# Kernel optimization log

Hardware: AMD Instinct MI355X
Metric: run time of the kernel (lower is better)

## Reference

```python
"""Hybrid streaming-encoder block: macaron SwiGLU pair around two parallel token mixers
(stick-breaking attention and forgetting attention) merged by per-channel sigmoid gates.

Inputs:  x (BATCH, SEQ, D_MODEL) float32 plus per-layer parameters stacked on a leading DEPTH axis.
Output:  (BATCH, SEQ, D_MODEL) float32.

Per layer:
  x = x + 1/2 * SwiGLU_1(RMSNorm(x))
  h = RMSNorm(x)
  [q_a,k_a,v_a | q_b,k_b,v_b | f_b] = h @ W_in          (one combined projection)
  y_a = StickBreakingAttn(q_a,k_a,v_a)                   (strictly causal, s < t)
  y_b = ForgettingAttn(q_b,k_b,v_b, f_b)                 (causal, s <= t)
  g_a, g_b = sigmoid(h @ W_gate + b_gate)                (per-channel, D_MODEL each)
  x = x + (g_a * (y_a @ W_up_a) + g_b * (y_b @ W_up_b)) @ W_out
  x = x + 1/2 * SwiGLU_2(RMSNorm(x))
Final RMSNorm.
Both mixers are per-frame causal, which is strictly inside the CHUNK-causal constraint.
"""
import jax, jax.numpy as jnp
from jax import lax
import numpy as np

D_MODEL = 1024
BATCH = 8
SEQ = 2048
DEPTH = 1

Q_BLOCK = 128
HEAD_DIM = 64
N_HEADS_SB = 8
N_HEADS_FOX = 8
WIDTH_SB = N_HEADS_SB * HEAD_DIM
WIDTH_FOX = N_HEADS_FOX * HEAD_DIM
IN_COLS = 3 * WIDTH_SB + 3 * WIDTH_FOX + N_HEADS_FOX
D_FF = 2816
RMS_EPS = 1e-6
ATTN_SCALE = HEAD_DIM ** -0.5
FORGET_BIAS_MEAN = 2.0


def rms_norm(x, g):
    xf = x.astype(jnp.float32)
    y = xf * lax.rsqrt(jnp.mean(xf * xf, axis=-1, keepdims=True) + RMS_EPS)
    return (y * g.astype(jnp.float32)).astype(x.dtype)


def swiglu(h, w_gate, w_up, w_down):
    return (jax.nn.silu(h @ w_gate) * (h @ w_up)) @ w_down


def split_heads(t, n_heads):
    b, s, _ = t.shape
    return t.reshape(b, s, n_heads, HEAD_DIM).transpose(0, 2, 1, 3)


def merge_heads(t):
    b, h, s, d = t.shape
    return t.transpose(0, 2, 1, 3).reshape(b, s, h * d)


def stick_breaking_attention(q, k, v):
    """q,k,v: (B,H,S,dh). A[t,s] = beta[t,s] * prod_{s<j<t} (1 - beta[t,j]), s < t."""
    seq = q.shape[2]
    outs = []
    for i in range(seq // Q_BLOCK):
        q0 = i * Q_BLOCK
        k_end = q0 + Q_BLOCK
        z = jnp.einsum('bhqd,bhkd->bhqk', q[:, :, q0:k_end], k[:, :, :k_end]).astype(jnp.float32) * ATTN_SCALE
        t_pos = q0 + jnp.arange(Q_BLOCK)[:, None]
        s_pos = jnp.arange(k_end)[None, :]
        strict = s_pos < t_pos
        log_not_beta = jnp.where(strict, jax.nn.log_sigmoid(-z), 0.0)
        between = lax.cumsum(log_not_beta, axis=3, reverse=True) - log_not_beta
        weights = jnp.where(strict, jnp.exp(jax.nn.log_sigmoid(z) + between), 0.0)
        outs.append(jnp.einsum('bhqk,bhkd->bhqd', weights.astype(v.dtype), v[:, :, :k_end]))
    return jnp.concatenate(outs, axis=2)


def forgetting_attention(q, k, v, log_f_cum):
    """q,k,v: (B,H,S,dh); log_f_cum: (B,H,S) inclusive cumsum of log forget gates (float32).
    logit[t,s] = q_t.k_s/sqrt(d) + sum_{s<j<=t} log f_j, softmax over s <= t."""
    seq = q.shape[2]
    outs = []
    for i in range(seq // Q_BLOCK):
        q0 = i * Q_BLOCK
        k_end = q0 + Q_BLOCK
        logits = jnp.einsum('bhqd,bhkd->bhqk', q[:, :, q0:k_end], k[:, :, :k_end]).astype(jnp.float32) * ATTN_SCALE
        logits = logits + log_f_cum[:, :, q0:k_end, None] - log_f_cum[:, :, None, :k_end]
        t_pos = q0 + jnp.arange(Q_BLOCK)[:, None]
        s_pos = jnp.arange(k_end)[None, :]
        logits = jnp.where(s_pos <= t_pos, logits, -jnp.inf)
        probs = jax.nn.softmax(logits, axis=-1)
        outs.append(jnp.einsum('bhqk,bhkd->bhqd', probs.astype(v.dtype), v[:, :, :k_end]))
    return jnp.concatenate(outs, axis=2)


def setup_inputs(seed: int = 0) -> dict:
    key = jax.random.key(seed)
    ks = jax.random.split(key, 20)
    f32 = jnp.float32

    def dense(k, fan_in, fan_out):
        return jax.random.normal(k, (DEPTH, fan_in, fan_out), f32) * fan_in ** -0.5

    def gain(k, shape):
        return 1.0 + 0.02 * jax.random.normal(k, shape, f32)

    return {
        'x': jax.random.normal(ks[0], (BATCH, SEQ, D_MODEL), f32),
        'norm_ffn1': gain(ks[1], (DEPTH, D_MODEL)),
        'w_ffn1_gate': dense(ks[2], D_MODEL, D_FF),
        'w_ffn1_up': dense(ks[3], D_MODEL, D_FF),
        'w_ffn1_down': dense(ks[4], D_FF, D_MODEL),
        'norm_mix': gain(ks[5], (DEPTH, D_MODEL)),
        'w_in': dense(ks[6], D_MODEL, IN_COLS),
        'b_forget': FORGET_BIAS_MEAN + 0.1 * jax.random.normal(ks[7], (DEPTH, N_HEADS_FOX), f32),
        'w_gate': dense(ks[8], D_MODEL, 2 * D_MODEL),
        'b_gate': 0.02 * jax.random.normal(ks[9], (DEPTH, 2 * D_MODEL), f32),
        'w_up_a': dense(ks[10], WIDTH_SB, D_MODEL),
        'w_up_b': dense(ks[11], WIDTH_FOX, D_MODEL),
        'w_out': dense(ks[12], D_MODEL, D_MODEL),
        'norm_ffn2': gain(ks[13], (DEPTH, D_MODEL)),
        'w_ffn2_gate': dense(ks[14], D_MODEL, D_FF),
        'w_ffn2_up': dense(ks[15], D_MODEL, D_FF),
        'w_ffn2_down': dense(ks[16], D_FF, D_MODEL),
        'norm_final': gain(ks[17], (D_MODEL,)),
    }


def reference(x, norm_ffn1, w_ffn1_gate, w_ffn1_up, w_ffn1_down, norm_mix, w_in, b_forget,
              w_gate, b_gate, w_up_a, w_up_b, w_out, norm_ffn2, w_ffn2_gate, w_ffn2_up,
              w_ffn2_down, norm_final):
    splits = np.cumsum([WIDTH_SB, WIDTH_SB, WIDTH_SB, WIDTH_FOX, WIDTH_FOX, WIDTH_FOX]).tolist()
    for l in range(DEPTH):
        x = x + 0.5 * swiglu(rms_norm(x, norm_ffn1[l]), w_ffn1_gate[l], w_ffn1_up[l], w_ffn1_down[l])

        h = rms_norm(x, norm_mix[l])
        proj = h @ w_in[l]
        q_a, k_a, v_a, q_b, k_b, v_b, f_logit = jnp.split(proj, splits, axis=-1)

        y_a = merge_heads(stick_breaking_attention(
            split_heads(q_a, N_HEADS_SB), split_heads(k_a, N_HEADS_SB), split_heads(v_a, N_HEADS_SB)))

        log_f = jax.nn.log_sigmoid((f_logit + b_forget[l]).astype(jnp.float32))
        log_f_cum = jnp.cumsum(log_f, axis=1).transpose(0, 2, 1)
        y_b = merge_heads(forgetting_attention(
            split_heads(q_b, N_HEADS_FOX), split_heads(k_b, N_HEADS_FOX), split_heads(v_b, N_HEADS_FOX),
            log_f_cum))

        gates = jax.nn.sigmoid(h @ w_gate[l] + b_gate[l])
        g_a, g_b = jnp.split(gates, 2, axis=-1)
        mixed = g_a * (y_a @ w_up_a[l]) + g_b * (y_b @ w_up_b[l])
        x = x + mixed @ w_out[l]

        x = x + 0.5 * swiglu(rms_norm(x, norm_ffn2[l]), w_ffn2_gate[l], w_ffn2_up[l], w_ffn2_down[l])
    return rms_norm(x, norm_final)
```

## Files before the change

### kernel.hip

```cpp
#include <hip/hip_runtime.h>
#include <hip/hip_cooperative_groups.h>
#include <cstdio>
#include <cstdint>
#include <cmath>
namespace pg8 {
#define PG8_LAS __attribute__((address_space(3)))
typedef unsigned short bf16_t;
typedef short bf16x8 __attribute__((ext_vector_type(8)));
typedef float f32x4 __attribute__((ext_vector_type(4)));
typedef unsigned u32x4 __attribute__((ext_vector_type(4)));
constexpr int BM = 256, BK = 64, HALF = 128, HTB = HALF * BK * 2  , STAGE_BYTES = 8 * HTB, NXCD = 8, WGM = 8;

__host__ __device__ __forceinline__ int lds_byte(int r, int c) { const int st = (r >> 4) * 2 + (c >> 5), rr = r & 15, cc = c & 31, ob = rr * 64 + cc * 2; return st * 1024 + (ob ^ (((ob >> 9) & 1) << 5)); }
__host__ __device__ __forceinline__ void stage_rc(int b, int& R, int& C) { const int st = b / 1024, sb = b % 1024, swz = sb ^ (((sb >> 9) & 1) << 5); R = (st >> 1) * 16 + swz / 64; C = (st & 1) * 32 + (swz % 64) / 2; }
__host__ __device__ __forceinline__ int perm32(int rho) { const int n = rho >> 4, i = rho & 15; return 8 * (i >> 2) + 4 * n + (i & 3); }

struct Unit { int pm, pn; };
struct Gemm { const bf16_t* A; const bf16_t* Bt; int M, N, K, lda, grp_tiles, grp_cols; };

struct StaticOrder {
    int nM, nN, nwg, G, c;
    __host__ __device__ void init(int M, int N, int G_, int c_) { nM = M / BM; nN = N / BM; nwg = nM * nN; G = G_; c = c_; }
    __host__ __device__ bool next(int i, Unit& u) const {
        const long L = (long)i * G + c; if (L >= nwg) return false;
        int wgid = (int)L; { const int q = nwg / NXCD, r = nwg % NXCD, xcd = wgid % NXCD, off = wgid / NXCD; wgid = (xcd < r ? xcd * (q + 1) : r * (q + 1) + (xcd - r) * q) + off; }
        const int nig = WGM * nN, gid = wgid / nig, fm = gid * WGM, gsz = (nM - fm) < WGM ? (nM - fm) : WGM;
        u.pm = fm + ((wgid % nig) % gsz); u.pn = (wgid % nig) / gsz; return true;
    }
    __device__ __forceinline__ void a_ready(const Unit&) const {}
    __device__ __forceinline__ void done(const Unit&) const {}
};

typedef float f32x2_t __attribute__((ext_vector_type(2))); typedef __bf16 bf16x2_t __attribute__((ext_vector_type(2)));
__device__ __forceinline__ unsigned cvt_pk_bf16(float lo, float hi) { f32x2_t v = {lo, hi}; bf16x2_t b = __builtin_convertvector(v, bf16x2_t); return __builtin_bit_cast(unsigned, b); }
constexpr float LOG2E = 1.4426950408889634f;
__device__ __forceinline__ float sigmoid_f(float v) { return __builtin_amdgcn_rcpf(1.0f + __builtin_amdgcn_exp2f(-v * LOG2E)); }
__device__ __forceinline__ u32x4 pack8(const f32x4 a, const f32x4 b) { u32x4 w; w.x = cvt_pk_bf16(a[0], a[1]); w.y = cvt_pk_bf16(a[2], a[3]); w.z = cvt_pk_bf16(b[0], b[1]); w.w = cvt_pk_bf16(b[2], b[3]); return w; }

struct EpiSwiGLU {
    static constexpr bool PERM = true, AFTER_DRAIN = false;
    bf16_t* O; int ldc;
    __device__ __forceinline__ void operator()(const f32x4 (&acc)[2][2][4][2], const Unit& u, int wr, int wc, int fr, int fq) const {
        const int row0 = u.pm * BM + wr * 64 + fr, col0 = u.pn * HALF + wc * 32 + 8 * fq;
#pragma unroll
        for (int ai = 0; ai < 2; ++ai)
#pragma unroll
            for (int m = 0; m < 4; ++m) { bf16_t* rowp = O + (size_t)(row0 + ai * HALF + m * 16) * ldc + col0;
                f32x4 v[2];
#pragma unroll
                for (int n = 0; n < 2; ++n) { const f32x4 g = acc[ai][0][m][n], up = acc[ai][1][m][n];
#pragma unroll
                    for (int e = 0; e < 4; ++e) v[n][e] = g[e] * sigmoid_f(g[e]) * up[e]; }
                *(u32x4*)rowp = pack8(v[0], v[1]); }
    }
};
struct EpiResF32 {
    static constexpr bool PERM = false, AFTER_DRAIN = false;
    float* X; int ldc; float scale;
    __device__ __forceinline__ void operator()(const f32x4 (&acc)[2][2][4][2], const Unit& u, int wr, int wc, int fr, int fq) const {
        const int row0 = u.pm * BM + wr * 64 + fr, col0 = u.pn * BM + wc * 32 + 4 * fq;
#pragma unroll
        for (int ai = 0; ai < 2; ++ai)
#pragma unroll
            for (int m = 0; m < 4; ++m) { float* rowp = X + (size_t)(row0 + ai * HALF + m * 16) * ldc + col0;
#pragma unroll
                for (int bj = 0; bj < 2; ++bj)
#pragma unroll
                    for (int n = 0; n < 2; ++n) { f32x4* p = (f32x4*)(rowp + bj * HALF + n * 16); *p = *p + acc[ai][bj][m][n] * scale; } }
    }
};
struct EpiQKVG {
    static constexpr bool PERM = true, AFTER_DRAIN = false;
    bf16_t* QKV; bf16_t* G; const float* bgate; float c2;
    __device__ __forceinline__ void operator()(const f32x4 (&acc)[2][2][4][2], const Unit& u, int wr, int wc, int fr, int fq) const {
        const int row0 = u.pm * BM + wr * 64 + fr;
        if (u.pn < 12) {
            const float sc = (u.pn < 2 || (u.pn >= 6 && u.pn < 8)) ? c2 : 1.0f;
            const int col0 = u.pn * BM + wc * 32 + 8 * fq;
#pragma unroll
            for (int ai = 0; ai < 2; ++ai)
#pragma unroll
                for (int m = 0; m < 4; ++m) { bf16_t* rowp = QKV + (size_t)(row0 + ai * HALF + m * 16) * 3072 + col0;
#pragma unroll
                    for (int bj = 0; bj < 2; ++bj) *(u32x4*)(rowp + bj * HALF) = pack8(acc[ai][bj][m][0] * sc, acc[ai][bj][m][1] * sc); }
        } else {
            const int col0 = (u.pn - 12) * BM + wc * 32 + 8 * fq;
            f32x4 bv[2][2];
#pragma unroll
            for (int bj = 0; bj < 2; ++bj)
#pragma unroll
                for (int n = 0; n < 2; ++n) bv[bj][n] = *(const f32x4*)(bgate + col0 + bj * HALF + 4 * n);
#pragma unroll
            for (int ai = 0; ai < 2; ++ai)
#pragma unroll
                for (int m = 0; m < 4; ++m) { bf16_t* rowp = G + (size_t)(row0 + ai * HALF + m * 16) * 2048 + col0;
#pragma unroll
                    for (int bj = 0; bj < 2; ++bj) { f32x4 v[2];
#pragma unroll
                        for (int n = 0; n < 2; ++n) { const f32x4 t = acc[ai][bj][m][n] + bv[bj][n];
#pragma unroll
                            for (int e = 0; e < 4; ++e) v[n][e] = sigmoid_f(t[e]); }
                        *(u32x4*)(rowp + bj * HALF) = pack8(v[0], v[1]); } }
        }
    }
};
struct EpiGateMul {
    static constexpr bool PERM = true, AFTER_DRAIN = false;
    bf16_t* U; const bf16_t* G; int ldc;
    __device__ __forceinline__ void operator()(const f32x4 (&acc)[2][2][4][2], const Unit& u, int wr, int wc, int fr, int fq) const {
        const int row0 = u.pm * BM + wr * 64 + fr, col0 = u.pn * BM + wc * 32 + 8 * fq;
#pragma unroll
        for (int ai = 0; ai < 2; ++ai)
#pragma unroll
            for (int m = 0; m < 4; ++m) { const size_t off = (size_t)(row0 + ai * HALF + m * 16) * ldc + col0;
#pragma unroll
                for (int bj = 0; bj < 2; ++bj) { const u32x4 gw = *(const u32x4*)(G + off + bj * HALF);
                    f32x4 g0, g1;
                    g0[0] = __uint_as_float(gw.x << 16); g0[1] = __uint_as_float(gw.x & 0xffff0000u); g0[2] = __uint_as_float(gw.y << 16); g0[3] = __uint_as_float(gw.y & 0xffff0000u);
                    g1[0] = __uint_as_float(gw.z << 16); g1[1] = __uint_as_float(gw.z & 0xffff0000u); g1[2] = __uint_as_float(gw.w << 16); g1[3] = __uint_as_float(gw.w & 0xffff0000u);
                    *(u32x4*)(U + off + bj * HALF) = pack8(acc[ai][bj][m][0] * g0, acc[ai][bj][m][1] * g1); } }
    }
};

template <class Epi, class Sched, bool ALIGN_EPI = false, bool SP2 = false>
__device__ __forceinline__ void gemm_phase(PG8_LAS unsigned char* lds, const Gemm g, const Sched& S, const Epi& E) {
    const int tid = threadIdx.x, wid = __builtin_amdgcn_readfirstlane(tid >> 6), lane = tid & 63, wr = wid >> 2, wc = wid & 3, fr = lane & 15, fq = lane >> 4;
    const int K = g.K, nt = K / BK;
    unsigned voffA[2], voffB[2];
#pragma unroll
    for (int i = 0; i < 2; ++i) { int R, C; stage_rc(tid * 16 + i * 8192, R, C); const int Rb = Epi::PERM ? ((R & ~31) + perm32(R & 31)) : R;
        voffA[i] = (unsigned)(R * g.lda + C) * 2u; voffB[i] = (unsigned)(Rb * K + C) * 2u; }
    const size_t kstep = (size_t)(BK * 2);
    const size_t hstepA = (size_t)HALF * g.lda * 2, hstepB = (size_t)HALF * K * 2;
    const size_t tstepA = 2 * hstepA, tstepB = 2 * hstepB;
    const unsigned ldsw = (unsigned)wid * 1024u;
    const int aoff = lds_byte(wr * 64 + fr, fq * 8), boff = lds_byte(wc * 32 + fr, fq * 8);
#define PG8_SA(b, h) (((b) * 2 + (h)) * HTB)
#define PG8_SB(b, h) ((4 + (b) * 2 + (h)) * HTB)
#define PG8_STAGE(bufoff, gbase, voff) do { _Pragma("unroll") for (int _i = 0; _i < 2; ++_i) \
        __builtin_amdgcn_global_load_lds((const unsigned*)((const char*)(gbase) + (voff)[_i]), (PG8_LAS unsigned*)(lds + (bufoff) + ldsw + _i * 8192), 16, 0, 0); } while (0)
#define PG8_LDA(dst, b, h) do { _Pragma("unroll") for (int m = 0; m < 4; ++m) _Pragma("unroll") for (int k = 0; k < 2; ++k) dst[m][k] = *(const PG8_LAS bf16x8*)(lds + PG8_SA(b, h) + aoff + m * 2048 + k * 1024); } while (0)
#define PG8_LDB(dst, b, h) do { _Pragma("unroll") for (int n = 0; n < 2; ++n) _Pragma("unroll") for (int k = 0; k < 2; ++k) dst[n][k] = *(const PG8_LAS bf16x8*)(lds + PG8_SB(b, h) + boff + n * 2048 + k * 1024); } while (0)
#define PG8_MMA(ai, bj, At, Bt) do { __builtin_amdgcn_s_setprio(1); _Pragma("unroll") for (int m = 0; m < 4; ++m) _Pragma("unroll") for (int n = 0; n < 2; ++n) _Pragma("unroll") for (int k = 0; k < 2; ++k) \
        acc[ai][bj][m][n] = __builtin_amdgcn_mfma_f32_16x16x32_bf16(Bt[n][k], At[m][k], acc[ai][bj][m][n], 0, 0, 0); __builtin_amdgcn_s_setprio(0); } while (0)
#define PG8_WAIT_V(n) asm volatile("s_waitcnt vmcnt(" #n ")" ::: "memory")
#define PG8_WAIT_L(n) asm volatile("s_waitcnt lgkmcnt(" #n ")" ::: "memory")
#define PG8_BAR __builtin_amdgcn_s_barrier()
#define PG8_SCHED __builtin_amdgcn_sched_barrier(0)
    Unit cur, nxt; int ui = 0;
    if (!S.next(0, cur)) return;
    f32x4 acc[2][2][4][2];
#pragma unroll
    for (int a = 0; a < 2; ++a)
#pragma unroll
        for (int b = 0; b < 2; ++b)
#pragma unroll
            for (int m = 0; m < 4; ++m)
#pragma unroll
                for (int n = 0; n < 2; ++n) acc[a][b][m][n] = (f32x4){0.f, 0.f, 0.f, 0.f};
    bf16x8 At[4][2], B0[2][2], B1[2][2];
    const char* cA = (const char*)g.A + (size_t)cur.pm * tstepA + (size_t)((cur.pn / g.grp_tiles) * g.grp_cols) * 2; const char* cB = (const char*)g.Bt + (size_t)cur.pn * tstepB;
    S.a_ready(cur);
    if constexpr (SP2) {
        PG8_STAGE(PG8_SB(0, 0), cB, voffB); PG8_STAGE(PG8_SB(0, 1), cB + hstepB, voffB); PG8_STAGE(PG8_SA(0, 0), cA, voffA); PG8_STAGE(PG8_SA(0, 1), cA + hstepA, voffA);
        if (wr == 1) PG8_BAR;
        PG8_WAIT_V(2); PG8_BAR;
        PG8_STAGE(PG8_SB(1, 0), cB + kstep, voffB); PG8_STAGE(PG8_SA(1, 0), cA + kstep, voffA); PG8_STAGE(PG8_SB(1, 1), cB + hstepB + kstep, voffB);
        PG8_WAIT_V(6); PG8_BAR;
    } else {
        PG8_STAGE(PG8_SB(0, 0), cB, voffB); PG8_STAGE(PG8_SA(0, 0), cA, voffA); PG8_STAGE(PG8_SB(0, 1), cB + hstepB, voffB); PG8_STAGE(PG8_SA(0, 1), cA + hstepA, voffA);
        if (wr == 1) PG8_BAR;
        PG8_WAIT_V(4); PG8_BAR;
        PG8_STAGE(PG8_SB(1, 0), cB + kstep, voffB); PG8_STAGE(PG8_SA(1, 0), cA + kstep, voffA); PG8_STAGE(PG8_SB(1, 1), cB + hstepB + kstep, voffB);
        PG8_WAIT_V(6); PG8_BAR;
    }
    for (;;) {
        const bool has_next = S.next(ui + 1, nxt);
        const char* nA = has_next ? (const char*)g.A + (size_t)nxt.pm * tstepA + (size_t)((nxt.pn / g.grp_tiles) * g.grp_cols) * 2 : cA; const char* nB = has_next ? (const char*)g.Bt + (size_t)nxt.pn * tstepB : cB;
        for (int t = 0; t < nt; t += 2) {
            const bool last = (t == nt - 2);
            const char* a1 = cA + (size_t)(t + 1) * kstep;
            const char* a2 = last ? nA : cA + (size_t)(t + 2) * kstep; const char* b2 = last ? nB : cB + (size_t)(t + 2) * kstep;
            const char* a3 = a2 + kstep; const char* b3 = b2 + kstep;
            if (last && has_next) S.a_ready(nxt);
            if constexpr (SP2) {
            PG8_LDB(B0, 0, 0); PG8_LDB(B1, 0, 1); PG8_SCHED; PG8_LDA(At, 0, 0); PG8_STAGE(PG8_SA(1, 1), a1 + hstepA, voffA);
            PG8_WAIT_V(8); PG8_WAIT_L(0); PG8_BAR; PG8_MMA(0, 0, At, B0); PG8_MMA(0, 1, At, B1); PG8_BAR; PG8_SCHED;
            PG8_LDA(At, 0, 1); PG8_STAGE(PG8_SB(0, 0), b2, voffB); PG8_STAGE(PG8_SB(0, 1), b2 + hstepB, voffB); PG8_STAGE(PG8_SA(0, 0), a2, voffA);
            PG8_WAIT_V(8); PG8_WAIT_L(0); PG8_BAR; PG8_MMA(1, 0, At, B0); PG8_MMA(1, 1, At, B1); PG8_BAR; PG8_SCHED;
            PG8_LDB(B0, 1, 0); PG8_LDB(B1, 1, 1); PG8_SCHED; PG8_LDA(At, 1, 0); PG8_STAGE(PG8_SA(0, 1), a2 + hstepA, voffA);
            PG8_WAIT_V(8); PG8_WAIT_L(0); PG8_BAR; PG8_MMA(0, 0, At, B0); PG8_MMA(0, 1, At, B1); PG8_BAR; PG8_SCHED;
            PG8_LDA(At, 1, 1); PG8_STAGE(PG8_SB(1, 0), b3, voffB); PG8_STAGE(PG8_SB(1, 1), b3 + hstepB, voffB); PG8_STAGE(PG8_SA(1, 0), a3, voffA);
            PG8_WAIT_V(8); PG8_WAIT_L(0); PG8_BAR; PG8_MMA(1, 0, At, B0); PG8_MMA(1, 1, At, B1); PG8_BAR; PG8_SCHED;
            } else {
            PG8_LDB(B0, 0, 0); PG8_SCHED; PG8_LDA(At, 0, 0); PG8_STAGE(PG8_SA(1, 1), a1 + hstepA, voffA);
            PG8_WAIT_L(8); PG8_BAR; PG8_WAIT_L(0); PG8_MMA(0, 0, At, B0); PG8_BAR; PG8_SCHED;
            PG8_LDB(B1, 0, 1); PG8_STAGE(PG8_SB(0, 0), b2, voffB);
            PG8_BAR; PG8_WAIT_L(0); PG8_MMA(0, 1, At, B1); PG8_BAR;
            PG8_LDA(At, 0, 1); PG8_STAGE(PG8_SA(0, 0), a2, voffA);
            PG8_BAR; PG8_WAIT_L(0); PG8_MMA(1, 0, At, B0); PG8_BAR; PG8_SCHED;
            PG8_STAGE(PG8_SB(0, 1), b2 + hstepB, voffB);
            PG8_WAIT_V(6); PG8_BAR; PG8_MMA(1, 1, At, B1); PG8_BAR;
            PG8_LDB(B0, 1, 0); PG8_SCHED; PG8_LDA(At, 1, 0); PG8_STAGE(PG8_SA(0, 1), a2 + hstepA, voffA);
            PG8_WAIT_L(8); PG8_BAR; PG8_WAIT_L(0); PG8_MMA(0, 0, At, B0); PG8_BAR; PG8_SCHED;
            PG8_LDB(B1, 1, 1); PG8_STAGE(PG8_SB(1, 0), b3, voffB);
            PG8_BAR; PG8_WAIT_L(0); PG8_MMA(0, 1, At, B1); PG8_BAR;
            PG8_LDA(At, 1, 1); PG8_STAGE(PG8_SA(1, 0), a3, voffA);
            PG8_BAR; PG8_WAIT_L(0); PG8_MMA(1, 0, At, B0); PG8_BAR; PG8_SCHED;
            PG8_STAGE(PG8_SB(1, 1), b3 + hstepB, voffB);
            PG8_WAIT_V(6); PG8_BAR; PG8_MMA(1, 1, At, B1); PG8_BAR;
            }
        }
        if constexpr (ALIGN_EPI) { if (wr == 0) PG8_BAR; }
        if constexpr (!Epi::AFTER_DRAIN) { E(acc, cur, wr, wc, fr, fq); S.done(cur); }
        if (!has_next) break;
#pragma unroll
        for (int a = 0; a < 2; ++a)
#pragma unroll
            for (int b = 0; b < 2; ++b)
#pragma unroll
                for (int m = 0; m < 4; ++m)
#pragma unroll
                    for (int n = 0; n < 2; ++n) acc[a][b][m][n] = (f32x4){0.f, 0.f, 0.f, 0.f};
        cur = nxt; cA = nA; cB = nB; ++ui;
        if constexpr (ALIGN_EPI) { if (wr == 1) PG8_BAR; }
    }
    PG8_WAIT_V(0);
    if constexpr (!ALIGN_EPI) { if (wr == 0) PG8_BAR; }
    PG8_BAR;
    if constexpr (Epi::AFTER_DRAIN) { E.fused(acc, cur, wr, wc, fr, fq, lds, wid, lane); S.done(cur); }
#undef PG8_SA
#undef PG8_SB
#undef PG8_STAGE
#undef PG8_LDA
#undef PG8_LDB
#undef PG8_MMA
#undef PG8_WAIT_V
#undef PG8_WAIT_L
#undef PG8_BAR
#undef PG8_SCHED
}
}
namespace att {
#define ALAS __attribute__((address_space(3)))
typedef unsigned short bf16_t;
typedef short bf16x8 __attribute__((ext_vector_type(8)));
typedef short s16x4 __attribute__((ext_vector_type(4)));
typedef float f32x16 __attribute__((ext_vector_type(16)));
typedef float f32x4 __attribute__((ext_vector_type(4)));
typedef unsigned u32x4 __attribute__((ext_vector_type(4)));
typedef unsigned u32x2 __attribute__((ext_vector_type(2)));
constexpr int SEQ = 2048, QP = 3072, YP = 1024;
constexpr int KBUF = 0, VBUF = 16384, LFC_OFF = 32768, RED_OFF = 40960, ATT_LDS = 41216;
typedef float f32x2_t __attribute__((ext_vector_type(2))); typedef __bf16 bf16x2_t __attribute__((ext_vector_type(2)));
__device__ __forceinline__ unsigned cvtpk(float lo, float hi) { f32x2_t v = {lo, hi}; bf16x2_t b = __builtin_convertvector(v, bf16x2_t); return __builtin_bit_cast(unsigned, b); }
__device__ __forceinline__ s16x4 vtr(const ALAS unsigned char* p) { return __builtin_bit_cast(s16x4, __builtin_amdgcn_ds_read_tr16_b64_v4i16((ALAS s16x4*)p)); }
__device__ __forceinline__ float halfswap_max(float v) { auto rr = __builtin_amdgcn_permlane32_swap(__float_as_uint(v), __float_as_uint(v), false, false); return fmaxf(__uint_as_float(rr[0]), __uint_as_float(rr[1])); }
__device__ __forceinline__ float halfswap_sum(float v) { auto rr = __builtin_amdgcn_permlane32_swap(__float_as_uint(v), __float_as_uint(v), false, false); return __uint_as_float(rr[0]) + __uint_as_float(rr[1]); }

template <int MODE>
__device__ __forceinline__ void attn_unit(int b, int h, int qb, const bf16_t* __restrict__ QKV, bf16_t* __restrict__ Y, ALAS unsigned char* lds) {
    const int tid = threadIdx.x, lane = tid & 63, r32 = lane & 31, hi = lane >> 5, wid = __builtin_amdgcn_readfirstlane(tid >> 6);
    const int q0 = qb * 256, qw = q0 + 32 * wid, q = qw + r32;
    const size_t rowbase = (size_t)b * SEQ;
    const int colq = (MODE ? 1536 : 0) + h * 64, colk = colq + 512, colv = colq + 1024;
    bf16x8 qr[4];
    { const bf16_t* Qp = QKV + (rowbase + q) * QP + colq + hi * 8;
#pragma unroll
      for (int d0 = 0; d0 < 4; ++d0) qr[d0] = *(const bf16x8*)(Qp + d0 * 16); }
    const bf16_t* ksrc = QKV + (rowbase + lane) * QP + colk + wid * 8;
    const bf16_t* vsrc = QKV + (rowbase + 16 * (wid & 3) + (lane >> 2)) * QP + colv + (wid >> 2) * 32 + (lane & 3) * 8;
    const int sto = wid * 1024 + lane * 16;
    const int NT = (q0 + 256) / 64;
    const int koff = hi * 1024 + r32 * 16;
    const int voff = ((lane >> 4) & 1) * 32 + (lane & 3) * 8 + (4 * hi + ((lane & 15) >> 2)) * 64;
    f32x16 o0, o1;
#pragma unroll
    for (int r = 0; r < 16; ++r) { o0[r] = 0.f; o1[r] = 0.f; }
    float m_run = -1e30f, l_run = 0.f, carry = 0.f;
    { const int t0 = MODE ? 0 : NT - 1;
      const u32x4 kr = *(const u32x4*)(ksrc + (size_t)t0 * 64 * QP), vr = *(const u32x4*)(vsrc + (size_t)t0 * 64 * QP);
      *(ALAS u32x4*)(lds + KBUF + sto) = kr; *(ALAS u32x4*)(lds + VBUF + sto) = vr; }
    __syncthreads();
    for (int i = 0; i < NT; ++i) {
        const int t = MODE ? i : NT - 1 - i, tn = MODE ? t + 1 : t - 1;
        const bool more = (i + 1 < NT);
        u32x4 kr = {0u, 0u, 0u, 0u}, vr = {0u, 0u, 0u, 0u};
        if (more) { kr = *(const u32x4*)(ksrc + (size_t)tn * 64 * QP); vr = *(const u32x4*)(vsrc + (size_t)tn * 64 * QP); }
        const int bo = (i & 1) * 8192;
        if (64 * t <= qw + 31) {
            f32x16 p0, p1;
#pragma unroll
            for (int r = 0; r < 16; ++r) { p0[r] = 0.f; p1[r] = 0.f; }
#pragma unroll
            for (int d0 = 0; d0 < 4; ++d0) {
                const bf16x8 k0 = *(const ALAS bf16x8*)(lds + KBUF + bo + koff + d0 * 2048);
                const bf16x8 k1 = *(const ALAS bf16x8*)(lds + KBUF + bo + koff + d0 * 2048 + 512);
                p0 = __builtin_amdgcn_mfma_f32_32x32x16_bf16(k0, qr[d0], p0, 0, 0, 0);
                p1 = __builtin_amdgcn_mfma_f32_32x32x16_bf16(k1, qr[d0], p1, 0, 0, 0);
            }
            const int kv0 = 64 * t + 4 * hi;
            const bool diag = (64 * t + 63 >= qw);
            if (MODE == 1) {
#pragma unroll
                for (int g4 = 0; g4 < 4; ++g4) {
                    const f32x4 b0 = *(const ALAS f32x4*)(lds + LFC_OFF + (kv0 + 8 * g4) * 4), b1 = *(const ALAS f32x4*)(lds + LFC_OFF + (kv0 + 32 + 8 * g4) * 4);
#pragma unroll
                    for (int e = 0; e < 4; ++e) { p0[4 * g4 + e] += b0[e]; p1[4 * g4 + e] += b1[e]; }
                }
                if (diag) {
#pragma unroll
                    for (int r = 0; r < 16; ++r) { const int kv = kv0 + (r & 3) + 8 * (r >> 2); if (kv > q) p0[r] = -INFINITY; if (kv + 32 > q) p1[r] = -INFINITY; }
                }
                float mx = fmaxf(p0[0], p1[0]);
#pragma unroll
                for (int r = 1; r < 16; ++r) mx = fmaxf(mx, fmaxf(p0[r], p1[r]));
                mx = halfswap_max(mx);
                const float m_new = fmaxf(m_run, mx), f = __builtin_amdgcn_exp2f(m_run - m_new);
                m_run = m_new;
                float rs = 0.f;
#pragma unroll
                for (int r = 0; r < 16; ++r) { p0[r] = __builtin_amdgcn_exp2f(p0[r] - m_new); p1[r] = __builtin_amdgcn_exp2f(p1[r] - m_new); rs += p0[r] + p1[r]; }
                l_run = l_run * f + rs;
#pragma unroll
                for (int r = 0; r < 16; ++r) { o0[r] *= f; o1[r] *= f; }
            } else {
                f32x16 n0, n1;
#pragma unroll
                for (int r = 0; r < 16; ++r) {
                    { const float z = p0[r], lab = __builtin_amdgcn_logf(1.0f + __builtin_amdgcn_exp2f(-fabsf(z))), L = fminf(z, 0.f) - lab; p0[r] = L; n0[r] = L - z; }
                    { const float z = p1[r], lab = __builtin_amdgcn_logf(1.0f + __builtin_amdgcn_exp2f(-fabsf(z))), L = fminf(z, 0.f) - lab; p1[r] = L; n1[r] = L - z; }
                }
                if (diag) {
#pragma unroll
                    for (int r = 0; r < 16; ++r) { const int kv = kv0 + (r & 3) + 8 * (r >> 2);
                        if (kv >= q) { p0[r] = -INFINITY; n0[r] = 0.f; } if (kv + 32 >= q) { p1[r] = -INFINITY; n1[r] = 0.f; } }
                }
                float T[8], X[8];
#pragma unroll
                for (int k = 0; k < 8; ++k) {
                    const float gsum = (k < 4) ? ((n0[4 * k] + n0[4 * k + 1]) + (n0[4 * k + 2] + n0[4 * k + 3])) : ((n1[4 * (k - 4)] + n1[4 * (k - 4) + 1]) + (n1[4 * (k - 4) + 2] + n1[4 * (k - 4) + 3]));
                    auto rr = __builtin_amdgcn_permlane32_swap(__float_as_uint(gsum), __float_as_uint(gsum), false, false);
                    const float vlo = __uint_as_float(rr[0]), vhi = __uint_as_float(rr[1]);
                    T[k] = vlo + vhi; X[k] = hi ? 0.f : vhi;
                }
                float suf = carry;
#pragma unroll
                for (int k = 7; k >= 0; --k) {
                    const float base = suf + X[k];
                    if (k < 4) { const int r = 4 * k; const float b3 = base, b2 = b3 + n0[r + 3], b1 = b2 + n0[r + 2], b0 = b1 + n0[r + 1];
                        p0[r] = __builtin_amdgcn_exp2f(p0[r] + b0); p0[r + 1] = __builtin_amdgcn_exp2f(p0[r + 1] + b1); p0[r + 2] = __builtin_amdgcn_exp2f(p0[r + 2] + b2); p0[r + 3] = __builtin_amdgcn_exp2f(p0[r + 3] + b3); }
                    else { const int r = 4 * (k - 4); const float b3 = base, b2 = b3 + n1[r + 3], b1 = b2 + n1[r + 2], b0 = b1 + n1[r + 1];
                        p1[r] = __builtin_amdgcn_exp2f(p1[r] + b0); p1[r + 1] = __builtin_amdgcn_exp2f(p1[r + 1] + b1); p1[r + 2] = __builtin_amdgcn_exp2f(p1[r + 2] + b2); p1[r + 3] = __builtin_amdgcn_exp2f(p1[r + 3] + b3); }
                    suf += T[k];
                }
                carry = suf;
            }
            bf16x8 pw[4];
#pragma unroll
            for (int ks = 0; ks < 4; ++ks) { const int r = 8 * (ks & 1); u32x4 w;
                if (ks < 2) { w.x = cvtpk(p0[r], p0[r + 1]); w.y = cvtpk(p0[r + 2], p0[r + 3]); w.z = cvtpk(p0[r + 4], p0[r + 5]); w.w = cvtpk(p0[r + 6], p0[r + 7]); }
                else        { w.x = cvtpk(p1[r], p1[r + 1]); w.y = cvtpk(p1[r + 2], p1[r + 3]); w.z = cvtpk(p1[r + 4], p1[r + 5]); w.w = cvtpk(p1[r + 6], p1[r + 7]); }
                pw[ks] = __builtin_bit_cast(bf16x8, w); }
#pragma unroll
            for (int ks = 0; ks < 4; ++ks) {
                const ALAS unsigned char* vp = lds + VBUF + bo + voff + ks * 1024;
                const s16x4 a0 = vtr(vp), a1 = vtr(vp + 512), c0 = vtr(vp + 4096), c1 = vtr(vp + 4096 + 512);
                const bf16x8 vf0 = {a0[0], a0[1], a0[2], a0[3], a1[0], a1[1], a1[2], a1[3]}, vf1 = {c0[0], c0[1], c0[2], c0[3], c1[0], c1[1], c1[2], c1[3]};
                o0 = __builtin_amdgcn_mfma_f32_32x32x16_bf16(vf0, pw[ks], o0, 0, 0, 0);
                o1 = __builtin_amdgcn_mfma_f32_32x32x16_bf16(vf1, pw[ks], o1, 0, 0, 0);
            }
        }
        if (more) { const int bn = ((i + 1) & 1) * 8192; *(ALAS u32x4*)(lds + KBUF + bn + sto) = kr; *(ALAS u32x4*)(lds + VBUF + bn + sto) = vr; }
        __syncthreads();
    }
    float inv = 1.0f;
    if (MODE == 1) { const float lt = halfswap_sum(l_run); inv = 1.0f / lt; }
    bf16_t* Yp = Y + (rowbase + q) * YP + (MODE ? 512 : 0) + h * 64 + 4 * hi;
#pragma unroll
    for (int g4 = 0; g4 < 4; ++g4) {
        u32x2 w0, w1;
        w0.x = cvtpk(o0[4 * g4] * inv, o0[4 * g4 + 1] * inv); w0.y = cvtpk(o0[4 * g4 + 2] * inv, o0[4 * g4 + 3] * inv);
        w1.x = cvtpk(o1[4 * g4] * inv, o1[4 * g4 + 1] * inv); w1.y = cvtpk(o1[4 * g4 + 2] * inv, o1[4 * g4 + 3] * inv);
        *(u32x2*)(Yp + 8 * g4) = w0; *(u32x2*)(Yp + 32 + 8 * g4) = w1;
    }
}
__device__ __forceinline__ void fox_bias_scan(const float* __restrict__ LF, int bh, ALAS unsigned char* lds) {
    const int tid = threadIdx.x, lane = tid & 63, wid = tid >> 6;
    const f32x4 v = *(const f32x4*)(LF + (size_t)bh * SEQ + 4 * tid);
    const float s1 = v[0], s2 = s1 + v[1], s3 = s2 + v[2], s4 = s3 + v[3];
    float inc = s4;
#pragma unroll
    for (int o = 1; o < 64; o <<= 1) { const float up = __shfl_up(inc, o); if (lane >= o) inc += up; }
    ALAS float* red = (ALAS float*)(lds + RED_OFF);
    if (lane == 63) red[wid] = inc;
    __syncthreads();
    float woff = 0.f;
    for (int w = 0; w < wid; ++w) woff += red[w];
    const float ex = woff + inc - s4;
    const float c = -1.4426950408889634f;
    f32x4 o; o[0] = c * (ex + s1); o[1] = c * (ex + s2); o[2] = c * (ex + s3); o[3] = c * (ex + s4);
    *(ALAS f32x4*)(lds + LFC_OFF + 16 * tid) = o;
    __syncthreads();
}
}
namespace cg = cooperative_groups;
constexpr int NWAVES = 8;
constexpr int BATCH = 8, SEQ = 2048, D = 1024, FF = 2816, M = BATCH * SEQ, INC = 3080;
constexpr float RMS_EPS = 1e-6f;
constexpr float C2 = 0.125f * 1.4426950408889634f;
constexpr size_t MiB = 1u << 20;
constexpr size_t WS_LF = 1 * MiB;
constexpr size_t WS_W1GU = 2 * MiB, WS_W1D = 13 * MiB, WS_W2GU = 19 * MiB, WS_W2D = 30 * MiB, WS_WQKVG = 36 * MiB, WS_WUP = 46 * MiB, WS_WOUT = 48 * MiB;
constexpr size_t WS_XN = 52 * MiB;
constexpr size_t WS_BIG = 84 * MiB;
constexpr size_t WS_GATES = 180 * MiB;
constexpr size_t WS_END = 244 * MiB;
constexpr int LDS_BYTES = 147456;

typedef unsigned short bf16;
typedef unsigned v4u __attribute__((ext_vector_type(4)));
typedef float f32x4 __attribute__((ext_vector_type(4)));
#define LAS __attribute__((address_space(3)))
#define LDS_WAIT() asm volatile("s_waitcnt lgkmcnt(0)" ::: "memory")
__device__ __forceinline__ unsigned pk2(float lo, float hi) { return pg8::cvt_pk_bf16(lo, hi); }
__device__ __forceinline__ float wave_sum(float v) {
#pragma unroll
    for (int o = 1; o < 64; o <<= 1) v += __shfl_xor(v, o);
    return v;
}
__device__ __forceinline__ void transpose_item(const float* __restrict__ W, int ldw, int k0, int n0, bf16* __restrict__ WT, int ldt, int drow0, int dk0, LAS float* scr, int lane) {
#pragma unroll 8
    for (int i = 0; i < 32; ++i) { const int kk = 2 * i + (lane >> 5); scr[kk * 33 + (lane & 31)] = W[(size_t)(k0 + kk) * ldw + n0 + (lane & 31)]; }
    LDS_WAIT(); asm volatile("" ::: "memory");
    const int c = lane & 7;
#pragma unroll
    for (int j = 0; j < 4; ++j) { const int n = (lane >> 3) + 8 * j; const LAS float* s = scr + (8 * c) * 33 + n;
        v4u o; o.x = pk2(s[0 * 33], s[1 * 33]); o.y = pk2(s[2 * 33], s[3 * 33]); o.z = pk2(s[4 * 33], s[5 * 33]); o.w = pk2(s[6 * 33], s[7 * 33]);
        *(v4u*)(WT + (size_t)(drow0 + n) * ldt + dk0 + k0 + 8 * c) = o; }
    LDS_WAIT(); asm volatile("" ::: "memory");
}
#define XB_TMO      128
#define XB_XCNT(j)  (256  + 64 * (j))
#define XB_XSUB(j)  (1280 + 64 * (j))
#define XB_XGEN(j)  (2304 + 64 * (j))
#define XB_TOP      3328
#define XB_TOPGEN   3392
#define XCD_BAR_WORDS 3456
#define XB_SPIN_CAP (1u << 18)

__device__ __forceinline__ unsigned xb_ld(unsigned* p)              { return __hip_atomic_load(p, __ATOMIC_RELAXED, __HIP_MEMORY_SCOPE_AGENT); }
__device__ __forceinline__ unsigned xb_add(unsigned* p, unsigned v) { return __hip_atomic_fetch_add(p, v, __ATOMIC_RELAXED, __HIP_MEMORY_SCOPE_AGENT); }
__device__ __forceinline__ unsigned xb_xcc_id() { return (unsigned)__builtin_amdgcn_s_getreg((3 << 11) | 20) & 0xFu; }
#define XB_SPIN(cond, bar) do { unsigned _sp = 0; while (cond) { __builtin_amdgcn_s_sleep(1); \
    if ((++_sp & 255u) == 0u) { if (xb_ld(&(bar)[XB_TMO])) break; if (_sp > XB_SPIN_CAP) { atomicAdd(&(bar)[XB_TMO], 1u); break; } } } } while (0)

struct XcdBarrier {
    unsigned* bar; unsigned x;
    volatile LAS unsigned* st;
};

__device__ __forceinline__ XcdBarrier xcd_barrier_post(unsigned* bar, volatile LAS unsigned* st) {
    XcdBarrier b; b.bar = bar; b.x = xb_xcc_id(); b.st = st;
    if (threadIdx.x == 0) (void)xb_add(&bar[XB_XCNT(b.x)], 1u);
    return b;
}
__device__ __forceinline__ void xcd_barrier_complete(unsigned* bar, unsigned x, unsigned& nloc, unsigned& nx) {
    const unsigned G = gridDim.x * gridDim.y * gridDim.z;
    unsigned sum, cnt, mine, sp = 0u;
    for (;;) {
        sum = 0u; cnt = 0u; mine = 0u;
#pragma unroll
        for (unsigned j = 0; j < 16; ++j) { const unsigned c = xb_ld(&bar[XB_XCNT(j)]); sum += c; cnt += (c > 0u) ? 1u : 0u; mine = (j == x) ? c : mine; }
        if (sum == G) break;
        __builtin_amdgcn_s_sleep(1);
        if ((++sp & 255u) == 0u) { if (xb_ld(&bar[XB_TMO])) break; if (sp > XB_SPIN_CAP) { atomicAdd(&bar[XB_TMO], 1u); break; } }
    }
    nloc = mine > 0u ? mine : 1u; nx = cnt > 0u ? cnt : 1u;
}

__device__ __forceinline__ void xcd_barrier(const XcdBarrier& b) {
    asm volatile("s_waitcnt vmcnt(0)" ::: "memory");
    __syncthreads();
    if (threadIdx.x == 0) {
        unsigned* bar = b.bar;
        __builtin_amdgcn_s_waitcnt(0);
        unsigned nloc = b.st[0], nx = b.st[1];
        if (nloc == 0u) { xcd_barrier_complete(bar, b.x, nloc, nx); b.st[0] = nloc; b.st[1] = nx; }
        const unsigned old = xb_add(&bar[XB_XSUB(b.x)], 1u);
        const unsigned gen = old / nloc;
        if (old + 1u == (gen + 1u) * nloc) {
            __builtin_amdgcn_fence(__ATOMIC_RELEASE, "agent");
            asm volatile("s_waitcnt vmcnt(0)" ::: "memory");
            const unsigned og = xb_add(&bar[XB_TOP], 1u);
            const unsigned tg = og / nx;
            if (og + 1u == (tg + 1u) * nx) xb_add(&bar[XB_TOPGEN], 1u);
            else XB_SPIN(xb_ld(&bar[XB_TOPGEN]) == tg, bar);
            __builtin_amdgcn_fence(__ATOMIC_ACQUIRE, "agent");
            xb_add(&bar[XB_XGEN(b.x)], 1u);
            asm volatile("s_waitcnt vmcnt(0)" ::: "memory");
        } else {
            XB_SPIN(xb_ld(&bar[XB_XGEN(b.x)]) == gen, bar);
            __builtin_amdgcn_fence(__ATOMIC_ACQUIRE, "agent");
            asm volatile("s_waitcnt vmcnt(0)" ::: "memory");
        }
    }
    __syncthreads();
}

struct Args { const float* in[18]; float* out; unsigned char* ws; int use_cg, pad; };
struct WItem { const float* W; int ldw, ncols32, K; bf16* WT; int ldt, mode, dk0; };
__device__ __forceinline__ void conv_matrix(const float* W, int ldw, int ncols, int K, bf16* WT, int ldt, int mode, int rowadd, int dk0, int& it, int gw, int NGW, LAS float* scr, int lane) {
    const int nb32 = ncols / 32, nitems = (K / 64) * nb32;
    int first = it + ((gw - it) % NGW + NGW) % NGW;
    for (int g = first; g < it + nitems; g += NGW) {
        const int r = g - it, kb = r / nb32, nb = r % nb32, k0 = 64 * kb, n0 = 32 * nb;
        int drow0 = n0 + rowadd;
        if (mode == 1) drow0 = 256 * (n0 / 128) + (n0 % 128);
        else if (mode == 2) drow0 = 256 * (n0 / 128) + 128 + (n0 % 128);
        transpose_item(W, ldw, k0, n0, WT, ldt, drow0, dk0, scr, lane);
    }
    it += nitems;
}
__device__ __forceinline__ void rms_row(const float* xrow, const f32x4 (&g)[4], f32x4 (&v)[4], int lane) {
    const f32x4* xr = (const f32x4*)xrow + lane; float s2 = 0.f;
#pragma unroll
    for (int j = 0; j < 4; ++j) { v[j] = xr[64 * j]; s2 += (v[j].x * v[j].x + v[j].y * v[j].y) + (v[j].z * v[j].z + v[j].w * v[j].w); }
    const float rstd = 1.0f / sqrtf(wave_sum(s2) * (1.0f / D) + RMS_EPS);
#pragma unroll
    for (int j = 0; j < 4; ++j) v[j] = v[j] * rstd * g[j];
}
__device__ __forceinline__ void store_row_bf16(bf16* orow, const f32x4 (&v)[4], int lane) {
    unsigned long long* o8 = (unsigned long long*)orow + lane;
#pragma unroll
    for (int j = 0; j < 4; ++j) o8[64 * j] = (unsigned long long)pk2(v[j].x, v[j].y) | ((unsigned long long)pk2(v[j].z, v[j].w) << 32);
}
__device__ __forceinline__ void norm_phase_bf16(const float* X, const float* gain, bf16* XN, int gw, int NGW, int lane) {
    f32x4 g[4];
#pragma unroll
    for (int j = 0; j < 4; ++j) g[j] = ((const f32x4*)gain)[lane + 64 * j];
    for (int m = gw; m < M; m += NGW) { f32x4 v[4]; rms_row(X + (size_t)m * D, g, v, lane); store_row_bf16(XN + (size_t)m * D, v, lane); }
}

#define GRID_SYNC() xcd_barrier(bar)
__global__ void __launch_bounds__(NWAVES * 64, 2) mk_fwd(Args args) {
    extern __shared__ __attribute__((aligned(16))) unsigned char lds_raw[];
    LAS unsigned char* lds = (LAS unsigned char*)lds_raw;
    if (args.use_cg) { cg::grid_group grid = cg::this_grid(); grid.sync(); }
    const int tid = threadIdx.x, lane = tid & 63, wave = __builtin_amdgcn_readfirstlane(tid >> 6);
    const int G = gridDim.x, bx = blockIdx.x;
    const int vcu = (G % 8 == 0) ? (bx % 8) * (G / 8) + bx / 8 : bx;
    const int gw = vcu * NWAVES + wave, NGW = G * NWAVES;
    unsigned char* ws = args.ws;
    const float* x = args.in[0];
    float* X = args.out;
    bf16* W1GU = (bf16*)(ws + WS_W1GU); bf16* W1D = (bf16*)(ws + WS_W1D); bf16* W2GU = (bf16*)(ws + WS_W2GU); bf16* W2D = (bf16*)(ws + WS_W2D);
    bf16* WQKVG = (bf16*)(ws + WS_WQKVG); bf16* WUP = (bf16*)(ws + WS_WUP); bf16* WOUT = (bf16*)(ws + WS_WOUT);
    bf16* XN = (bf16*)(ws + WS_XN); bf16* BIG = (bf16*)(ws + WS_BIG); bf16* GATES = (bf16*)(ws + WS_GATES);
    float* LF = (float*)(ws + WS_LF);
    volatile LAS unsigned* misc = (volatile LAS unsigned*)(lds + 131072 + 1024);
    if (tid < 2) misc[tid] = 0u;
    __syncthreads();
    XcdBarrier bar = xcd_barrier_post((unsigned*)ws, misc);

    {
        LAS float* scr = (LAS float*)(lds + wave * 16384);
        int it = 0;
        conv_matrix(args.in[2], FF, FF, D, W1GU, D, 1, 0, 0, it, gw, NGW, scr, lane);
        conv_matrix(args.in[3], FF, FF, D, W1GU, D, 2, 0, 0, it, gw, NGW, scr, lane);
        conv_matrix(args.in[4], D, D, FF, W1D, FF, 0, 0, 0, it, gw, NGW, scr, lane);
        conv_matrix(args.in[14], FF, FF, D, W2GU, D, 1, 0, 0, it, gw, NGW, scr, lane);
        conv_matrix(args.in[15], FF, FF, D, W2GU, D, 2, 0, 0, it, gw, NGW, scr, lane);
        conv_matrix(args.in[16], D, D, FF, W2D, FF, 0, 0, 0, it, gw, NGW, scr, lane);
        conv_matrix(args.in[6], INC, 3072, D, WQKVG, D, 0, 0, 0, it, gw, NGW, scr, lane);
        conv_matrix(args.in[8], 2048, 2048, D, WQKVG, D, 0, 3072, 0, it, gw, NGW, scr, lane);
        conv_matrix(args.in[10], D, D, 512, WUP, 512, 0, 0, 0, it, gw, NGW, scr, lane);
        conv_matrix(args.in[11], D, D, 512, WUP, 512, 0, 1024, 0, it, gw, NGW, scr, lane);
        conv_matrix(args.in[12], D, D, D, WOUT, 2048, 0, 0, 0, it, gw, NGW, scr, lane);
        conv_matrix(args.in[12], D, D, D, WOUT, 2048, 0, 0, 1024, it, gw, NGW, scr, lane);
        f32x4 g[4];
#pragma unroll
        for (int j = 0; j < 4; ++j) g[j] = ((const f32x4*)args.in[1])[lane + 64 * j];
        for (int m = gw; m < M; m += NGW) {
            const f32x4* xr = (const f32x4*)(x + (size_t)m * D) + lane; f32x4* xo = (f32x4*)(X + (size_t)m * D) + lane;
#pragma unroll
            for (int j = 0; j < 4; ++j) xo[64 * j] = xr[64 * j];
            f32x4 v[4]; rms_row(x + (size_t)m * D, g, v, lane); store_row_bf16(XN + (size_t)m * D, v, lane);
        }
    }
    GRID_SYNC();
    { pg8::Gemm g{XN, W1GU, M, 2 * FF, D, D, 1 << 20, 0}; pg8::StaticOrder S; S.init(M, 2 * FF, G, bx);
      pg8::EpiSwiGLU E{BIG, FF};
      pg8::gemm_phase<pg8::EpiSwiGLU, pg8::StaticOrder, true, true>(lds, g, S, E); }
    GRID_SYNC();
    { pg8::Gemm g{BIG, W1D, M, D, FF, FF, 1 << 20, 0}; pg8::StaticOrder S; S.init(M, D, G, bx);
      pg8::EpiResF32 E{X, D, 0.5f};
      pg8::gemm_phase<pg8::EpiResF32, pg8::StaticOrder, true, true>(lds, g, S, E); }
    GRID_SYNC();
    {
        f32x4 g[4];
#pragma unroll
        for (int j = 0; j < 4; ++j) g[j] = ((const f32x4*)args.in[5])[lane + 64 * j];
        const float* w_in = args.in[6];
        f32x4 wf[4][4][2];
#pragma unroll
        for (int j = 0; j < 4; ++j)
#pragma unroll
            for (int e = 0; e < 4; ++e) { const float* p = w_in + (size_t)(256 * j + 4 * lane + e) * INC + 3072; wf[j][e][0] = *(const f32x4*)p; wf[j][e][1] = *(const f32x4*)(p + 4); }
        const float bfg = args.in[7][lane & 7];
        for (int m = gw; m < M; m += NGW) {
            f32x4 v[4]; rms_row(X + (size_t)m * D, g, v, lane); store_row_bf16(XN + (size_t)m * D, v, lane);
            f32x4 a0 = {0.f, 0.f, 0.f, 0.f}, a1 = {0.f, 0.f, 0.f, 0.f};
#pragma unroll
            for (int j = 0; j < 4; ++j)
#pragma unroll
                for (int e = 0; e < 4; ++e) { a0 += wf[j][e][0] * v[j][e]; a1 += wf[j][e][1] * v[j][e]; }
            float fl[8] = {a0[0], a0[1], a0[2], a0[3], a1[0], a1[1], a1[2], a1[3]};
#pragma unroll
            for (int c = 0; c < 8; ++c) fl[c] = wave_sum(fl[c]);
            float mine = fl[0];
#pragma unroll
            for (int c = 1; c < 8; ++c) mine = ((lane & 7) == c) ? fl[c] : mine;
            if (lane < 8) { const float t = mine + bfg; const float ls = fminf(t, 0.f) - log1pf(expf(-fabsf(t)));
                LF[(size_t)((m / SEQ) * 8 + lane) * SEQ + (m % SEQ)] = ls; }
        }
    }
    GRID_SYNC();
    { pg8::Gemm g{XN, WQKVG, M, 5120, D, D, 1 << 20, 0}; pg8::StaticOrder S; S.init(M, 5120, G, bx);
      pg8::EpiQKVG E{BIG, GATES, args.in[9], C2};
      pg8::gemm_phase<pg8::EpiQKVG, pg8::StaticOrder, true, true>(lds, g, S, E); }
    GRID_SYNC();
    for (int pi = vcu; pi < 256; pi += G) {
        const int bh = pi >> 2, s = pi & 3, b = bh >> 3, h = bh & 7;
        att::attn_unit<0>(b, h, 7 - s, BIG, XN, lds);
        att::attn_unit<0>(b, h, s, BIG, XN, lds);
        att::fox_bias_scan(LF, bh, lds);
        att::attn_unit<1>(b, h, 7 - s, BIG, XN, lds);
        att::attn_unit<1>(b, h, s, BIG, XN, lds);
    }
    GRID_SYNC();
    { pg8::Gemm g{XN, WUP, M, 2048, 512, 1024, 4, 512}; pg8::StaticOrder S; S.init(M, 2048, G, bx);
      pg8::EpiGateMul E{BIG, GATES, 2048};
      pg8::gemm_phase<pg8::EpiGateMul, pg8::StaticOrder, true, true>(lds, g, S, E); }
    GRID_SYNC();
    { pg8::Gemm g{BIG, WOUT, M, D, 2048, 2048, 1 << 20, 0}; pg8::StaticOrder S; S.init(M, D, G, bx);
      pg8::EpiResF32 E{X, D, 1.0f};
      pg8::gemm_phase<pg8::EpiResF32, pg8::StaticOrder, true, true>(lds, g, S, E); }
    GRID_SYNC();
    norm_phase_bf16(X, args.in[13], XN, gw, NGW, lane);
    GRID_SYNC();
    { pg8::Gemm g{XN, W2GU, M, 2 * FF, D, D, 1 << 20, 0}; pg8::StaticOrder S; S.init(M, 2 * FF, G, bx);
      pg8::EpiSwiGLU E{BIG, FF};
      pg8::gemm_phase<pg8::EpiSwiGLU, pg8::StaticOrder, true, true>(lds, g, S, E); }
    GRID_SYNC();
    { pg8::Gemm g{BIG, W2D, M, D, FF, FF, 1 << 20, 0}; pg8::StaticOrder S; S.init(M, D, G, bx);
      pg8::EpiResF32 E{X, D, 0.5f};
      pg8::gemm_phase<pg8::EpiResF32, pg8::StaticOrder, true, true>(lds, g, S, E); }
    GRID_SYNC();
    {
        f32x4 g[4];
#pragma unroll
        for (int j = 0; j < 4; ++j) g[j] = ((const f32x4*)args.in[17])[lane + 64 * j];
        for (int m = gw; m < M; m += NGW) { f32x4 v[4]; rms_row(X + (size_t)m * D, g, v, lane); f32x4* xo = (f32x4*)(X + (size_t)m * D) + lane;
#pragma unroll
            for (int j = 0; j < 4; ++j) xo[64 * j] = v[j]; }
    }
}

extern "C" void kernel_launch(void* const* d_in, const int* in_sizes, int n_in, void* d_out, int out_size, void* d_ws, size_t ws_size, hipStream_t stream) {
    static int grid = 0;
    if (grid == 0) {
        if (n_in != 18 || in_sizes[0] != M * D || out_size != M * D || ws_size < WS_END) { fprintf(stderr, "kernel_launch: unexpected problem (n_in %d, in0 %d, out %d, ws %zu)\n", n_in, n_in > 0 ? in_sizes[0] : -1, out_size, ws_size); grid = -1; return; }
        int dev = 0, cus = 0, per_cu = 0;
        (void)hipGetDevice(&dev); (void)hipDeviceGetAttribute(&cus, hipDeviceAttributeMultiprocessorCount, dev);
        if (hipFuncSetAttribute((const void*)mk_fwd, hipFuncAttributeMaxDynamicSharedMemorySize, LDS_BYTES) != hipSuccess) { fprintf(stderr, "kernel_launch: hipFuncSetAttribute failed\n"); grid = -1; return; }
        if (hipOccupancyMaxActiveBlocksPerMultiprocessor(&per_cu, (const void*)mk_fwd, NWAVES * 64, LDS_BYTES) != hipSuccess || per_cu < 1) { fprintf(stderr, "kernel_launch: occupancy query gave %d\n", per_cu); per_cu = 1; (void)hipGetLastError(); }
        grid = cus * per_cu;
    }
    if (grid < 0) return;
    if (hipMemsetAsync(d_ws, 0, 16384, stream) != hipSuccess) { fprintf(stderr, "kernel_launch: memset failed\n"); return; }
    Args a{};
    for (int i = 0; i < 18; ++i) a.in[i] = (const float*)d_in[i];
    a.out = (float*)d_out; a.ws = (unsigned char*)d_ws; a.use_cg = 0; a.pad = 0;
    void* kargs[] = {&a};
    hipError_t e = hipLaunchCooperativeKernel((const void*)mk_fwd, dim3(grid), dim3(NWAVES * 64), kargs, LDS_BYTES, stream);
    if (e != hipSuccess) fprintf(stderr, "kernel_launch: cooperative launch failed: %s (grid %d)\n", hipGetErrorString(e), grid);
}
```

Before: 1.141 ms.

## Skip dead stick-breaking key tiles, drop residual copy, and pin thread id

Stick-breaking attention now tracks when every lane's accumulated log-survival carry falls below -152, a point where further contributions underflow in float32. Each wave sets a flag in LDS, and the block exits the key loop early once all waves are dead. The initial copy of x into the residual buffer is removed; the first residual epilogue reads the input x and writes X, so EpiResF32 gains a separate source pointer. An empty asm barrier on threadIdx.x is also added to influence register allocation. The early exit assumes terms below the threshold are negligible, which holds in float32 but changes the summation order slightly.

```diff
diff --git a/kernel.hip b/kernel.hip
--- a/kernel.hip
+++ b/kernel.hip
@@ -56,17 +56,17 @@
 };
 struct EpiResF32 {
     static constexpr bool PERM = false, AFTER_DRAIN = false;
-    float* X; int ldc; float scale;
+    const float* R; float* X; int ldc; float scale;
     __device__ __forceinline__ void operator()(const f32x4 (&acc)[2][2][4][2], const Unit& u, int wr, int wc, int fr, int fq) const {
         const int row0 = u.pm * BM + wr * 64 + fr, col0 = u.pn * BM + wc * 32 + 4 * fq;
 #pragma unroll
         for (int ai = 0; ai < 2; ++ai)
 #pragma unroll
-            for (int m = 0; m < 4; ++m) { float* rowp = X + (size_t)(row0 + ai * HALF + m * 16) * ldc + col0;
+            for (int m = 0; m < 4; ++m) { const size_t off = (size_t)(row0 + ai * HALF + m * 16) * ldc + col0;
 #pragma unroll
                 for (int bj = 0; bj < 2; ++bj)
 #pragma unroll
-                    for (int n = 0; n < 2; ++n) { f32x4* p = (f32x4*)(rowp + bj * HALF + n * 16); *p = *p + acc[ai][bj][m][n] * scale; } }
+                    for (int n = 0; n < 2; ++n) { const f32x4 r = *(const f32x4*)(R + off + bj * HALF + n * 16); *(f32x4*)(X + off + bj * HALF + n * 16) = r + acc[ai][bj][m][n] * scale; } }
     }
 };
 struct EpiQKVG {
@@ -124,7 +124,8 @@
 
 template <class Epi, class Sched, bool ALIGN_EPI = false, bool SP2 = false>
 __device__ __forceinline__ void gemm_phase(PG8_LAS unsigned char* lds, const Gemm g, const Sched& S, const Epi& E) {
-    const int tid = threadIdx.x, wid = __builtin_amdgcn_readfirstlane(tid >> 6), lane = tid & 63, wr = wid >> 2, wc = wid & 3, fr = lane & 15, fq = lane >> 4;
+    int tid_ = threadIdx.x; asm volatile("" : "+v"(tid_));
+    const int tid = tid_, wid = __builtin_amdgcn_readfirstlane(tid >> 6), lane = tid & 63, wr = wid >> 2, wc = wid & 3, fr = lane & 15, fq = lane >> 4;
     const int K = g.K, nt = K / BK;
     unsigned voffA[2], voffB[2];
 #pragma unroll
@@ -260,7 +261,8 @@
 
 template <int MODE>
 __device__ __forceinline__ void attn_unit(int b, int h, int qb, const bf16_t* __restrict__ QKV, bf16_t* __restrict__ Y, ALAS unsigned char* lds) {
-    const int tid = threadIdx.x, lane = tid & 63, r32 = lane & 31, hi = lane >> 5, wid = __builtin_amdgcn_readfirstlane(tid >> 6);
+    int tid_ = threadIdx.x; asm volatile("" : "+v"(tid_));
+    const int tid = tid_, lane = tid & 63, r32 = lane & 31, hi = lane >> 5, wid = __builtin_amdgcn_readfirstlane(tid >> 6);
     const int q0 = qb * 256, qw = q0 + 32 * wid, q = qw + r32;
     const size_t rowbase = (size_t)b * SEQ;
     const int colq = (MODE ? 1536 : 0) + h * 64, colk = colq + 512, colv = colq + 1024;
@@ -278,6 +280,8 @@
 #pragma unroll
     for (int r = 0; r < 16; ++r) { o0[r] = 0.f; o1[r] = 0.f; }
     float m_run = -1e30f, l_run = 0.f, carry = 0.f;
+    bool dead = false;
+    ALAS int* dflag = (ALAS int*)(lds + RED_OFF + 64);
     { const int t0 = MODE ? 0 : NT - 1;
       const u32x4 kr = *(const u32x4*)(ksrc + (size_t)t0 * 64 * QP), vr = *(const u32x4*)(vsrc + (size_t)t0 * 64 * QP);
       *(ALAS u32x4*)(lds + KBUF + sto) = kr; *(ALAS u32x4*)(lds + VBUF + sto) = vr; }
@@ -288,7 +292,7 @@
         u32x4 kr = {0u, 0u, 0u, 0u}, vr = {0u, 0u, 0u, 0u};
         if (more) { kr = *(const u32x4*)(ksrc + (size_t)tn * 64 * QP); vr = *(const u32x4*)(vsrc + (size_t)tn * 64 * QP); }
         const int bo = (i & 1) * 8192;
-        if (64 * t <= qw + 31) {
+        if (64 * t <= qw + 31 && !dead) {
             f32x16 p0, p1;
 #pragma unroll
             for (int r = 0; r < 16; ++r) { p0[r] = 0.f; p1[r] = 0.f; }
@@ -355,6 +359,7 @@
                     suf += T[k];
                 }
                 carry = suf;
+                dead = __all(carry < -152.0f) != 0;
             }
             bf16x8 pw[4];
 #pragma unroll
@@ -372,7 +377,13 @@
             }
         }
         if (more) { const int bn = ((i + 1) & 1) * 8192; *(ALAS u32x4*)(lds + KBUF + bn + sto) = kr; *(ALAS u32x4*)(lds + VBUF + bn + sto) = vr; }
+        if (MODE == 0 && lane == 0) dflag[(i & 1) * 8 + wid] = dead ? 1 : 0;
         __syncthreads();
+        if (MODE == 0) {
+            const ALAS int* fp = dflag + (i & 1) * 8;
+            const int all = fp[0] & fp[1] & fp[2] & fp[3] & fp[4] & fp[5] & fp[6] & fp[7];
+            if (all) { __syncthreads(); break; }
+        }
     }
     float inv = 1.0f;
     if (MODE == 1) { const float lt = halfswap_sum(l_run); inv = 1.0f / lt; }
@@ -582,9 +593,6 @@
 #pragma unroll
         for (int j = 0; j < 4; ++j) g[j] = ((const f32x4*)args.in[1])[lane + 64 * j];
         for (int m = gw; m < M; m += NGW) {
-            const f32x4* xr = (const f32x4*)(x + (size_t)m * D) + lane; f32x4* xo = (f32x4*)(X + (size_t)m * D) + lane;
-#pragma unroll
-            for (int j = 0; j < 4; ++j) xo[64 * j] = xr[64 * j];
             f32x4 v[4]; rms_row(x + (size_t)m * D, g, v, lane); store_row_bf16(XN + (size_t)m * D, v, lane);
         }
     }
@@ -594,7 +602,7 @@
       pg8::gemm_phase<pg8::EpiSwiGLU, pg8::StaticOrder, true, true>(lds, g, S, E); }
     GRID_SYNC();
     { pg8::Gemm g{BIG, W1D, M, D, FF, FF, 1 << 20, 0}; pg8::StaticOrder S; S.init(M, D, G, bx);
-      pg8::EpiResF32 E{X, D, 0.5f};
+      pg8::EpiResF32 E{x, X, D, 0.5f};
       pg8::gemm_phase<pg8::EpiResF32, pg8::StaticOrder, true, true>(lds, g, S, E); }
     GRID_SYNC();
     {
@@ -644,7 +652,7 @@
       pg8::gemm_phase<pg8::EpiGateMul, pg8::StaticOrder, true, true>(lds, g, S, E); }
     GRID_SYNC();
     { pg8::Gemm g{BIG, WOUT, M, D, 2048, 2048, 1 << 20, 0}; pg8::StaticOrder S; S.init(M, D, G, bx);
-      pg8::EpiResF32 E{X, D, 1.0f};
+      pg8::EpiResF32 E{X, X, D, 1.0f};
       pg8::gemm_phase<pg8::EpiResF32, pg8::StaticOrder, true, true>(lds, g, S, E); }
     GRID_SYNC();
     norm_phase_bf16(X, args.in[13], XN, gw, NGW, lane);
@@ -654,7 +662,7 @@
       pg8::gemm_phase<pg8::EpiSwiGLU, pg8::StaticOrder, true, true>(lds, g, S, E); }
     GRID_SYNC();
     { pg8::Gemm g{BIG, W2D, M, D, FF, FF, 1 << 20, 0}; pg8::StaticOrder S; S.init(M, D, G, bx);
-      pg8::EpiResF32 E{X, D, 0.5f};
+      pg8::EpiResF32 E{X, X, D, 0.5f};
       pg8::gemm_phase<pg8::EpiResF32, pg8::StaticOrder, true, true>(lds, g, S, E); }
     GRID_SYNC();
     {
```

New measurement: 1.061 ms. 7.0% less time.
